# Optimization experiments

Hardware: AMD Instinct MI355X
Metric: run time of the kernel (lower is better)

## Reference

```python
"""Hybrid bidirectional encoder layer: parallel head groups (Fourier mixing + 2-D neighbourhood attention)
sharing one combined input projection and one output projection, followed by a gated MLP with a
centred depthwise convolution over positions. Every sub-layer is modulated adaLN-style by a
per-sequence conditioning vector c. A single final RMSNorm closes the trunk.

Inputs:  x (BATCH, SEQ, D_MODEL) float32, c (BATCH, D_MODEL) float32, plus per-layer parameters
         stacked on a leading DEPTH axis.
Output:  (BATCH, SEQ, D_MODEL)
"""
import math
import jax, jax.numpy as jnp
from jax import lax

D_MODEL = 1024
BATCH = 8
SEQ = 2048
DEPTH = 1

GRID_W = 64
MIX_WIDTH = D_MODEL
FOURIER_WIDTH = MIX_WIDTH // 2
N_FOURIER_GROUPS = 4
FG_DIM = FOURIER_WIDTH // N_FOURIER_GROUPS
NA_WIDTH = MIX_WIDTH - FOURIER_WIDTH
HEAD_DIM = 64
NA_HEADS = NA_WIDTH // HEAD_DIM
WIN_R_MAX = 8
WIN_C = 16
IN_COLS = FOURIER_WIDTH + 3 * NA_WIDTH
D_FF = 2816
CONV_W = 3
N_MOD = 6
EPS = 1e-6
NEG_INF = -1e30


def rms_norm(x, g):
    xf = x.astype(jnp.float32)
    y = xf * lax.rsqrt(jnp.mean(xf * xf, axis=-1, keepdims=True) + EPS)
    return (y * g.astype(jnp.float32)).astype(x.dtype)


def modulate(h, shift, scale):
    return h * (1.0 + scale[:, None, :]) + shift[:, None, :]


def fourier_mix(u, w_four):
    B, S, _ = u.shape
    ug = u.reshape(B, S, N_FOURIER_GROUPS, FG_DIM).astype(jnp.float32)
    f = jnp.fft.fft2(ug, axes=(1, 3), norm="ortho").real.astype(u.dtype)
    y = jnp.einsum("bsgc,gcd->bsgd", f, w_four)
    return y.reshape(B, S, FOURIER_WIDTH)


def neighbourhood_attention(q, k, v, rpb):
    B, S, _ = q.shape
    rows = S // GRID_W
    kr = min(WIN_R_MAX, rows)

    def to_grid(t):
        return t.reshape(B, rows, GRID_W, NA_HEADS, HEAD_DIM).transpose(0, 3, 1, 2, 4)

    qg, kg, vg = to_grid(q), to_grid(k), to_grid(v)

    r = jnp.arange(rows)
    row_start = jnp.clip(r - kr // 2, 0, rows - kr)
    row_idx = row_start[:, None] + jnp.arange(kr)
    kb = jnp.take(kg, row_idx, axis=2)
    vb = jnp.take(vg, row_idx, axis=2)

    cols = jnp.arange(GRID_W)
    col_start = jnp.clip(cols - WIN_C // 2, 0, GRID_W - WIN_C)
    valid = (cols[None, :] >= col_start[:, None]) & (cols[None, :] < col_start[:, None] + WIN_C)

    dr = row_idx - r[:, None]
    dc = jnp.clip(cols[None, :] - cols[:, None], -(WIN_C - 1), WIN_C - 1)
    bias = rpb.astype(jnp.float32)[:, dr + (WIN_R_MAX - 1)]
    bias = bias[..., dc + (WIN_C - 1)]
    bias = jnp.where(valid, bias, NEG_INF).transpose(0, 1, 3, 2, 4)

    scale = 1.0 / math.sqrt(HEAD_DIM)
    s = jnp.einsum("bhrqd,bhrikd->bhrqik", qg, kb).astype(jnp.float32) * scale + bias[None]
    p = jax.nn.softmax(s.reshape(s.shape[:4] + (kr * GRID_W,)), axis=-1)
    p = p.reshape(s.shape).astype(v.dtype)
    o = jnp.einsum("bhrqik,bhrikd->bhrqd", p, vb)
    return o.transpose(0, 2, 3, 1, 4).reshape(B, S, NA_WIDTH)


def dwconv_centred(u, w, b):
    up = jnp.pad(u, ((0, 0), (1, 1), (0, 0)))
    return up[:, :-2] * w[0] + up[:, 1:-1] * w[1] + up[:, 2:] * w[2] + b


def setup_inputs(seed: int = 0) -> dict:
    key = jax.random.key(seed)
    ks = jax.random.split(key, 20)
    L, D = DEPTH, D_MODEL
    nrm = jax.random.normal
    return {
        "x": nrm(ks[0], (BATCH, SEQ, D), jnp.float32),
        "c": nrm(ks[1], (BATCH, D), jnp.float32),
        "w_ada": nrm(ks[2], (L, D, N_MOD * D), jnp.float32) * (0.5 * D ** -0.5),
        "b_ada": nrm(ks[3], (L, N_MOD * D), jnp.float32) * 0.02,
        "g_mix": 1.0 + 0.02 * nrm(ks[4], (L, D), jnp.float32),
        "w_in": nrm(ks[5], (L, D, IN_COLS), jnp.float32) * D ** -0.5,
        "w_four": nrm(ks[6], (L, N_FOURIER_GROUPS, FG_DIM, FG_DIM), jnp.float32) * FG_DIM ** -0.5,
        "rpb": nrm(ks[7], (L, NA_HEADS, 2 * WIN_R_MAX - 1, 2 * WIN_C - 1), jnp.float32) * 0.1,
        "g_four_out": 1.0 + 0.02 * nrm(ks[8], (L, FOURIER_WIDTH), jnp.float32),
        "g_na_out": 1.0 + 0.02 * nrm(ks[9], (L, NA_WIDTH), jnp.float32),
        "w_out": nrm(ks[10], (L, MIX_WIDTH, D), jnp.float32) * MIX_WIDTH ** -0.5,
        "g_ffn": 1.0 + 0.02 * nrm(ks[11], (L, D), jnp.float32),
        "w_up": nrm(ks[12], (L, D, 2 * D_FF), jnp.float32) * D ** -0.5,
        "conv_w": nrm(ks[13], (L, CONV_W, 2 * D_FF), jnp.float32) * CONV_W ** -0.5,
        "conv_b": nrm(ks[14], (L, 2 * D_FF), jnp.float32) * 0.02,
        "w_down": nrm(ks[15], (L, D_FF, D), jnp.float32) * D_FF ** -0.5,
        "g_final": 1.0 + 0.02 * nrm(ks[16], (D,), jnp.float32),
    }


def reference(x, c, w_ada, b_ada, g_mix, w_in, w_four, rpb, g_four_out, g_na_out, w_out,
              g_ffn, w_up, conv_w, conv_b, w_down, g_final):
    D = D_MODEL
    cs = jax.nn.silu(c)
    for l in range(DEPTH):
        mod = cs @ w_ada[l] + b_ada[l]
        sh1, sc1, gt1, sh2, sc2, gt2 = [mod[:, i * D:(i + 1) * D] for i in range(N_MOD)]

        h = modulate(rms_norm(x, g_mix[l]), sh1, sc1)
        proj = h @ w_in[l]
        u_f = proj[..., :FOURIER_WIDTH]
        q = proj[..., FOURIER_WIDTH:FOURIER_WIDTH + NA_WIDTH]
        k = proj[..., FOURIER_WIDTH + NA_WIDTH:FOURIER_WIDTH + 2 * NA_WIDTH]
        v = proj[..., FOURIER_WIDTH + 2 * NA_WIDTH:]
        y_f = rms_norm(fourier_mix(u_f, w_four[l]), g_four_out[l])
        y_na = rms_norm(neighbourhood_attention(q, k, v, rpb[l]), g_na_out[l])
        y = jnp.concatenate([y_f, y_na], axis=-1) @ w_out[l]
        x = x + gt1[:, None, :] * y

        h2 = modulate(rms_norm(x, g_ffn[l]), sh2, sc2)
        up = dwconv_centred(h2 @ w_up[l], conv_w[l], conv_b[l])
        a = jax.nn.silu(up[..., :D_FF]) * up[..., D_FF:]
        x = x + gt2[:, None, :] * (a @ w_down[l])
    return rms_norm(x, g_final)
```

## Files before the change

### kernel.hip

```cpp
#include <hip/hip_runtime.h>
#include <hip/hip_cooperative_groups.h>
#include <cstdio>
namespace cg = cooperative_groups;

#ifndef REPEAT_MASK
#define REPEAT_MASK 0
#endif
#ifndef MK_PER_PHASE
#define MK_PER_PHASE 0
#endif

#define LAS __attribute__((address_space(3)))
typedef unsigned short bf16_t;
typedef short bf16x8 __attribute__((ext_vector_type(8)));
typedef float f32x4 __attribute__((ext_vector_type(4)));
typedef float f32x2 __attribute__((ext_vector_type(2)));
typedef unsigned u32x4 __attribute__((ext_vector_type(4)));
typedef unsigned u32x2 __attribute__((ext_vector_type(2)));

constexpr int DM = 1024, NBATCH = 8, SEQ = 2048, NTOK = NBATCH * SEQ, DFF = 2816, NMOD = 6 * DM;
constexpr float EPS = 1e-6f;
constexpr int NTHREADS = 512, NWAVES = 8;
constexpr int LDS_STAGE = 131072, LDS_EXTRA = 20480, LDS_BYTES = LDS_STAGE + LDS_EXTRA;

constexpr size_t MiB = 1u << 20;
constexpr size_t WS_MOD = 0;
constexpr size_t WS_BAR = 512 * 1024;
constexpr size_t WS_SSQ1 = 1 * MiB;
constexpr size_t WS_SSQ2 = 2 * MiB;
constexpr size_t WS_WQK = 3 * MiB;
constexpr size_t WS_WA = 5 * MiB;
constexpr size_t WS_WOUT = 8 * MiB;
constexpr size_t WS_WUP = 10 * MiB;
constexpr size_t WS_WDN = 21 * MiB;
constexpr size_t WS_CS = 27 * MiB;
constexpr size_t WS_H = 43 * MiB;
constexpr size_t WS_VT = 75 * MiB;
constexpr size_t WS_QK = 107 * MiB;
constexpr size_t WS_VTA = 139 * MiB;
constexpr size_t WS_PQ = 155 * MiB;
constexpr size_t WS_YCAT = 187 * MiB;
constexpr size_t WS_A = 75 * MiB;
constexpr size_t WS_SIDE = 163 * MiB;
constexpr size_t WS_HE = 220 * MiB;
constexpr size_t WS_HO = 236 * MiB;
constexpr size_t WS_END = 252 * MiB;

struct Params {
    const float *x, *c, *w_ada, *b_ada, *g_mix, *w_in, *w_four, *rpb, *g_four_out, *g_na_out, *w_out, *g_ffn, *w_up, *conv_w, *conv_b, *w_down, *g_final;
    float* out; unsigned char* ws;
    int ph_lo, ph_hi;
};

__device__ __forceinline__ unsigned cvt_pk_bf16(float lo, float hi) { unsigned r; asm volatile("v_cvt_pk_bf16_f32 %0, %1, %2" : "=v"(r) : "v"(lo), "v"(hi)); return r; }
__device__ __forceinline__ float bf_lo(unsigned w) { return __uint_as_float(w << 16); }
__device__ __forceinline__ float bf_hi(unsigned w) { return __uint_as_float(w & 0xffff0000u); }
__device__ __forceinline__ float wave_sum(float v) {
#pragma unroll
    for (int o = 1; o < 64; o <<= 1) v += __shfl_xor(v, o);
    return v;
}
__device__ __forceinline__ float silu_f(float v) { return v * __builtin_amdgcn_rcpf(1.0f + __expf(-v)); }
template <int CTRL> __device__ __forceinline__ float dpp_f(float v) {
    return __builtin_bit_cast(float, __builtin_amdgcn_mov_dpp(__builtin_bit_cast(int, v), CTRL, 0xF, 0xF, true));
}

#define XB_TMO      128
#define XB_XCNT(j)  (256  + 64 * (j))
#define XB_XSUB(j)  (1280 + 64 * (j))
#define XB_XGEN(j)  (2304 + 64 * (j))
#define XB_TOP      3328
#define XB_TOPGEN   3392
#define XCD_BAR_WORDS 3456
#define XB_SPIN_CAP (1u << 20)
__device__ __forceinline__ unsigned xb_ld(unsigned* p)              { return __hip_atomic_load(p, __ATOMIC_RELAXED, __HIP_MEMORY_SCOPE_AGENT); }
__device__ __forceinline__ unsigned xb_add(unsigned* p, unsigned v) { return __hip_atomic_fetch_add(p, v, __ATOMIC_RELAXED, __HIP_MEMORY_SCOPE_AGENT); }
__device__ __forceinline__ unsigned xb_xcc_id() { return (unsigned)__builtin_amdgcn_s_getreg((3 << 11) | 20) & 0xFu; }
#define XB_SPIN(cond, bar) do { unsigned _sp = 0; while (cond) { __builtin_amdgcn_s_sleep(1); \
    if ((++_sp & 255u) == 0u) { if (xb_ld(&(bar)[XB_TMO])) break; if (_sp > XB_SPIN_CAP) { atomicAdd(&(bar)[XB_TMO], 1u); break; } } } } while (0)
struct XcdBarrier { unsigned* bar; unsigned x; volatile LAS unsigned* st; };
__device__ __forceinline__ XcdBarrier xcd_barrier_post(unsigned* bar, volatile LAS unsigned* st) {
    XcdBarrier b; b.bar = bar; b.x = xb_xcc_id(); b.st = st;
    if (threadIdx.x == 0) (void)xb_add(&bar[XB_XCNT(b.x)], 1u);
    return b;
}
__device__ __forceinline__ void xcd_barrier_complete(unsigned* bar, unsigned x, unsigned& nloc, unsigned& nx) {
    const unsigned G = gridDim.x * gridDim.y * gridDim.z;
    unsigned sum, cnt, mine, sp = 0u;
    for (;;) {
        sum = 0u; cnt = 0u; mine = 0u;
#pragma unroll
        for (unsigned j = 0; j < 16; ++j) { const unsigned c = xb_ld(&bar[XB_XCNT(j)]); sum += c; cnt += (c > 0u) ? 1u : 0u; mine = (j == x) ? c : mine; }
        if (sum == G) break;
        __builtin_amdgcn_s_sleep(1);
        if ((++sp & 255u) == 0u) { if (xb_ld(&bar[XB_TMO])) break; if (sp > XB_SPIN_CAP) { atomicAdd(&bar[XB_TMO], 1u); break; } }
    }
    nloc = mine > 0u ? mine : 1u; nx = cnt > 0u ? cnt : 1u;
}
__device__ __forceinline__ void xcd_barrier(const XcdBarrier& b) {
    asm volatile("s_waitcnt vmcnt(0)" ::: "memory");
    __syncthreads();
    if (threadIdx.x == 0) {
        unsigned* bar = b.bar;
        __builtin_amdgcn_s_waitcnt(0);
        unsigned nloc = b.st[0], nx = b.st[1];
        if (nloc == 0u) { xcd_barrier_complete(bar, b.x, nloc, nx); b.st[0] = nloc; b.st[1] = nx; }
        const unsigned old = xb_add(&bar[XB_XSUB(b.x)], 1u);
        const unsigned gen = old / nloc;
        if (old + 1u == (gen + 1u) * nloc) {
            __builtin_amdgcn_fence(__ATOMIC_RELEASE, "agent");
            asm volatile("s_waitcnt vmcnt(0)" ::: "memory");
            const unsigned og = xb_add(&bar[XB_TOP], 1u);
            const unsigned tg = og / nx;
            if (og + 1u == (tg + 1u) * nx) xb_add(&bar[XB_TOPGEN], 1u);
            else XB_SPIN(xb_ld(&bar[XB_TOPGEN]) == tg, bar);
            __builtin_amdgcn_fence(__ATOMIC_ACQUIRE, "agent");
            xb_add(&bar[XB_XGEN(b.x)], 1u);
            asm volatile("s_waitcnt vmcnt(0)" ::: "memory");
        } else {
            XB_SPIN(xb_ld(&bar[XB_XGEN(b.x)]) == gen, bar);
            __builtin_amdgcn_fence(__ATOMIC_ACQUIRE, "agent");
            asm volatile("s_waitcnt vmcnt(0)" ::: "memory");
        }
    }
    __syncthreads();
}

namespace pg8 {
constexpr int BM = 256, BK = 64, HALF = 128, HTB = HALF * BK * 2, NXCD = 8, WGM = 8;
__device__ __forceinline__ int lds_byte(int r, int c) { const int st = (r >> 4) * 2 + (c >> 5), rr = r & 15, cc = c & 31, ob = rr * 64 + cc * 2; return st * 1024 + (ob ^ (((ob >> 9) & 1) << 5)); }
__device__ __forceinline__ void stage_rc(int b, int& R, int& C) { const int st = b / 1024, sb = b % 1024, swz = sb ^ (((sb >> 9) & 1) << 5); R = (st >> 1) * 16 + swz / 64; C = (st & 1) * 32 + (swz % 64) / 2; }
__device__ __forceinline__ int perm32(int rho) { const int n = rho >> 4, i = rho & 15; return 8 * (i >> 2) + 4 * n + (i & 3); }

struct Unit { const char* pa; const char* pb; char* po; float* sp; int rp, RS, CS; int pm, pn; };

__device__ __forceinline__ void tile_map(int wgid, int nM, int nN, int& pm, int& pn) {
    const int nwg = nM * nN;
    { const int q = nwg / NXCD, r = nwg % NXCD, xcd = wgid % NXCD, off = wgid / NXCD; wgid = (xcd < r ? xcd * (q + 1) : r * (q + 1) + (xcd - r) * q) + off; }
    const int nig = WGM * nN, gid = wgid / nig, fm = gid * WGM, gsz = (nM - fm) < WGM ? (nM - fm) : WGM;
    pm = fm + ((wgid % nig) % gsz); pn = (wgid % nig) / gsz;
}

template <class Epi, class Sched>
__device__ __forceinline__ void gemm_phase(LAS unsigned char* lds, const int K, const Sched& S, const Epi& E) {
    const int tid = threadIdx.x, wid = __builtin_amdgcn_readfirstlane(tid >> 6), lane = tid & 63, wr = wid >> 2, wc = wid & 3, fr = lane & 15, fq = lane >> 4;
    const int nt = K / BK;
    unsigned voffA[2], voffB[2];
#pragma unroll
    for (int i = 0; i < 2; ++i) { int R, C; stage_rc(tid * 16 + i * 8192, R, C); const int Rb = Epi::PERM ? ((R & ~31) + perm32(R & 31)) : R;
        voffA[i] = (unsigned)(R * K + C) * 2u; voffB[i] = (unsigned)(Rb * K + C) * 2u; }
    const size_t kstep = (size_t)(BK * 2);
    const size_t hstep = (size_t)HALF * K * 2;
    const unsigned ldsw = (unsigned)wid * 1024u;
    const int aoff = lds_byte(wr * 64 + fr, fq * 8), boff = lds_byte(wc * 32 + fr, fq * 8);
#define PG8_SA(b, h) (((b) * 2 + (h)) * HTB)
#define PG8_SB(b, h) ((4 + (b) * 2 + (h)) * HTB)
#define PG8_STAGE(bufoff, gbase, voff) do { _Pragma("unroll") for (int _i = 0; _i < 2; ++_i) \
        __builtin_amdgcn_global_load_lds((const unsigned*)((const char*)(gbase) + (voff)[_i]), (LAS unsigned*)(lds + (bufoff) + ldsw + _i * 8192), 16, 0, 0); } while (0)
#define PG8_LDA(dst, b, h) do { _Pragma("unroll") for (int m = 0; m < 4; ++m) _Pragma("unroll") for (int k = 0; k < 2; ++k) dst[m][k] = *(const LAS bf16x8*)(lds + PG8_SA(b, h) + aoff + m * 2048 + k * 1024); } while (0)
#define PG8_LDB(dst, b, h) do { _Pragma("unroll") for (int n = 0; n < 2; ++n) _Pragma("unroll") for (int k = 0; k < 2; ++k) dst[n][k] = *(const LAS bf16x8*)(lds + PG8_SB(b, h) + boff + n * 2048 + k * 1024); } while (0)
#define PG8_MMA(ai, bj, At, Bt) do { __builtin_amdgcn_s_setprio(1); _Pragma("unroll") for (int m = 0; m < 4; ++m) _Pragma("unroll") for (int n = 0; n < 2; ++n) _Pragma("unroll") for (int k = 0; k < 2; ++k) \
        acc[ai][bj][m][n] = __builtin_amdgcn_mfma_f32_16x16x32_bf16(Bt[n][k], At[m][k], acc[ai][bj][m][n], 0, 0, 0); __builtin_amdgcn_s_setprio(0); } while (0)
#define PG8_WAIT_V(n) asm volatile("s_waitcnt vmcnt(" #n ")" ::: "memory")
#define PG8_WAIT_L(n) asm volatile("s_waitcnt lgkmcnt(" #n ")" ::: "memory")
#define PG8_BAR __builtin_amdgcn_s_barrier()
#define PG8_SCHED __builtin_amdgcn_sched_barrier(0)
    Unit cur, nxt; int ui = 0;
    if (!S.next(0, cur)) return;
    f32x4 acc[2][2][4][2];
#pragma unroll
    for (int a = 0; a < 2; ++a)
#pragma unroll
        for (int b = 0; b < 2; ++b)
#pragma unroll
            for (int m = 0; m < 4; ++m)
#pragma unroll
                for (int n = 0; n < 2; ++n) acc[a][b][m][n] = (f32x4){0.f, 0.f, 0.f, 0.f};
    bf16x8 At[4][2], B0[2][2], B1[2][2];
    const char* cA = cur.pa; const char* cB = cur.pb;
    PG8_STAGE(PG8_SB(0, 0), cB, voffB); PG8_STAGE(PG8_SA(0, 0), cA, voffA); PG8_STAGE(PG8_SB(0, 1), cB + hstep, voffB); PG8_STAGE(PG8_SA(0, 1), cA + hstep, voffA);
    if (wr == 1) PG8_BAR;
    PG8_WAIT_V(4); PG8_BAR;
    PG8_STAGE(PG8_SB(1, 0), cB + kstep, voffB); PG8_STAGE(PG8_SA(1, 0), cA + kstep, voffA); PG8_STAGE(PG8_SB(1, 1), cB + hstep + kstep, voffB);
    PG8_WAIT_V(6); PG8_BAR;
    for (;;) {
        const bool has_next = S.next(ui + 1, nxt);
        const char* nA = has_next ? nxt.pa : cA; const char* nB = has_next ? nxt.pb : cB;
        for (int t = 0; t < nt; t += 2) {
            const bool last = (t == nt - 2);
            const char* a1 = cA + (size_t)(t + 1) * kstep;
            const char* a2 = last ? nA : cA + (size_t)(t + 2) * kstep; const char* b2 = last ? nB : cB + (size_t)(t + 2) * kstep;
            const char* a3 = a2 + kstep; const char* b3 = b2 + kstep;
            PG8_LDB(B0, 0, 0); PG8_SCHED; PG8_LDA(At, 0, 0); PG8_STAGE(PG8_SA(1, 1), a1 + hstep, voffA);
            PG8_WAIT_L(8); PG8_BAR; PG8_WAIT_L(0); PG8_MMA(0, 0, At, B0); PG8_BAR; PG8_SCHED;
            PG8_LDB(B1, 0, 1); PG8_STAGE(PG8_SB(0, 0), b2, voffB);
            PG8_BAR; PG8_WAIT_L(0); PG8_MMA(0, 1, At, B1); PG8_BAR;
            PG8_LDA(At, 0, 1); PG8_STAGE(PG8_SA(0, 0), a2, voffA);
            PG8_BAR; PG8_WAIT_L(0); PG8_MMA(1, 0, At, B0); PG8_BAR; PG8_SCHED;
            PG8_STAGE(PG8_SB(0, 1), b2 + hstep, voffB);
            PG8_WAIT_V(6); PG8_BAR; PG8_MMA(1, 1, At, B1); PG8_BAR;
            PG8_LDB(B0, 1, 0); PG8_SCHED; PG8_LDA(At, 1, 0); PG8_STAGE(PG8_SA(0, 1), a2 + hstep, voffA);
            PG8_WAIT_L(8); PG8_BAR; PG8_WAIT_L(0); PG8_MMA(0, 0, At, B0); PG8_BAR; PG8_SCHED;
            PG8_LDB(B1, 1, 1); PG8_STAGE(PG8_SB(1, 0), b3, voffB);
            PG8_BAR; PG8_WAIT_L(0); PG8_MMA(0, 1, At, B1); PG8_BAR;
            PG8_LDA(At, 1, 1); PG8_STAGE(PG8_SA(1, 0), a3, voffA);
            PG8_BAR; PG8_WAIT_L(0); PG8_MMA(1, 0, At, B0); PG8_BAR; PG8_SCHED;
            PG8_STAGE(PG8_SB(1, 1), b3 + hstep, voffB);
            PG8_WAIT_V(6); PG8_BAR; PG8_MMA(1, 1, At, B1); PG8_BAR;
        }
        if constexpr (!Epi::AFTER_DRAIN) E(acc, cur, wr, wc, fr, fq);
        if (!has_next) break;
#pragma unroll
        for (int a = 0; a < 2; ++a)
#pragma unroll
            for (int b = 0; b < 2; ++b)
#pragma unroll
                for (int m = 0; m < 4; ++m)
#pragma unroll
                    for (int n = 0; n < 2; ++n) acc[a][b][m][n] = (f32x4){0.f, 0.f, 0.f, 0.f};
        cur = nxt; cA = nA; cB = nB; ++ui;
    }
    PG8_WAIT_V(0);
    if (wr == 0) PG8_BAR;
    PG8_BAR;
    if constexpr (Epi::AFTER_DRAIN) E.fused(acc, cur, wr, wc, fr, fq, lds, wid, lane);
#undef PG8_SA
#undef PG8_SB
#undef PG8_STAGE
#undef PG8_LDA
#undef PG8_LDB
#undef PG8_MMA
#undef PG8_WAIT_V
#undef PG8_WAIT_L
#undef PG8_BAR
#undef PG8_SCHED
}

struct EpiTileBf16 {
    static constexpr bool PERM = true, AFTER_DRAIN = false;
    __device__ __forceinline__ void operator()(const f32x4 (&acc)[2][2][4][2], const Unit& u, int wr, int wc, int fr, int fq) const {
        bf16_t* base = (bf16_t*)u.po + (size_t)wr * u.RS + (size_t)fr * u.rp + (size_t)(wc >> 1) * u.CS + (wc & 1) * 32 + 8 * fq;
#pragma unroll
        for (int ai = 0; ai < 2; ++ai)
#pragma unroll
            for (int m = 0; m < 4; ++m) { bf16_t* rowp = base + (size_t)(2 * ai) * u.RS + (size_t)(m * 16) * u.rp;
#pragma unroll
                for (int bj = 0; bj < 2; ++bj) { const f32x4 v0 = acc[ai][bj][m][0], v1 = acc[ai][bj][m][1];
                    u32x4 w; w.x = cvt_pk_bf16(v0[0], v0[1]); w.y = cvt_pk_bf16(v0[2], v0[3]); w.z = cvt_pk_bf16(v1[0], v1[1]); w.w = cvt_pk_bf16(v1[2], v1[3]);
                    *(u32x4*)(rowp + (size_t)(2 * bj) * u.CS) = w; } }
        if (u.sp) {
#pragma unroll
            for (int ai = 0; ai < 2; ++ai)
#pragma unroll
                for (int m = 0; m < 4; ++m) { float s = 0.f;
#pragma unroll
                    for (int bj = 0; bj < 2; ++bj)
#pragma unroll
                        for (int n = 0; n < 2; ++n) { const f32x4 v = acc[ai][bj][m][n]; s += (v[0] - v[1]) + (v[2] - v[3]); }
                    s += __shfl_xor(s, 16); s += __shfl_xor(s, 32);
                    if (fq == 0) u.sp[(size_t)(ai * HALF + wr * 64 + m * 16 + fr) * 32 + wc] = s; }
        }
    }
};
struct EpiResid {
    static constexpr bool PERM = false, AFTER_DRAIN = false;
    const float* base; float* out; const float* gate; float* ssq;
    __device__ __forceinline__ void operator()(const f32x4 (&acc)[2][2][4][2], const Unit& u, int wr, int wc, int fr, int fq) const {
        const int row0 = u.pm * BM + wr * 64 + fr, col0 = u.pn * BM + wc * 32 + 4 * fq, b = u.pm >> 3;
        f32x4 gv[2][2];
#pragma unroll
        for (int bj = 0; bj < 2; ++bj)
#pragma unroll
            for (int n = 0; n < 2; ++n) gv[bj][n] = *(const f32x4*)(gate + (size_t)b * NMOD + col0 + bj * HALF + n * 16);
#pragma unroll
        for (int ai = 0; ai < 2; ++ai)
#pragma unroll
// ... 320 lines not shown
    if (what & 4) for (int u = hidx * NTHREADS + tid; u < 2048 * 128; u += nh * NTHREADS) { const int kp = u >> 7, s0 = (u & 127) * 8, k = kp & 1023; float v[8];
#pragma unroll
        for (int j = 0; j < 8; ++j) { const float ang = (float)((k * (s0 + j)) & 2047) * (1.0f / 2048.0f); v[j] = (kp >= 1024 ? __builtin_amdgcn_sinf(ang) : __builtin_amdgcn_cosf(ang)) * 0.022097086912079608f; }
        u32x4 o; o.x = cvt_pk_bf16(v[0], v[1]); o.y = cvt_pk_bf16(v[2], v[3]); o.z = cvt_pk_bf16(v[4], v[5]); o.w = cvt_pk_bf16(v[6], v[7]);
        *(u32x4*)(CS + (size_t)kp * 1024 + s0) = o; }
}

__device__ __forceinline__ void pass_norm_mod(const float* src, const float* ssq, const float* g, const float* mod, int sh_off, int sc_off, bf16_t* dst) {
    constexpr int RW = 4;
    const int lane = threadIdx.x & 63, gw = blockIdx.x * NWAVES + (threadIdx.x >> 6), NGW = gridDim.x * NWAVES;
    if (!ssq && NGW == 2048) {
        const int rowb = gw * 8, b = rowb >> 11;
        f32x4 mul[4], sh[4];
#pragma unroll
        for (int j = 0; j < 4; ++j) { const f32x4 gg = ((const f32x4*)g)[lane + 64 * j], sc = ((const f32x4*)(mod + (size_t)b * NMOD + sc_off))[lane + 64 * j];
            mul[j] = gg * (1.0f + sc); sh[j] = ((const f32x4*)(mod + (size_t)b * NMOD + sh_off))[lane + 64 * j]; }
#pragma unroll
        for (int half = 0; half < 2; ++half) {
            f32x4 v[RW][4];
#pragma unroll
            for (int q = 0; q < RW; ++q) { const f32x4* xr = (const f32x4*)(src + (size_t)(rowb + half * RW + q) * DM) + lane;
#pragma unroll
                for (int j = 0; j < 4; ++j) v[q][j] = xr[64 * j]; }
#pragma unroll
            for (int q = 0; q < RW; ++q) { float t = 0.f;
#pragma unroll
                for (int j = 0; j < 4; ++j) t += (v[q][j][0] * v[q][j][0] + v[q][j][1] * v[q][j][1]) + (v[q][j][2] * v[q][j][2] + v[q][j][3] * v[q][j][3]);
                t = wave_sum(t); const float rstd = 1.0f / sqrtf(t * (1.0f / DM) + EPS);
                u32x2* o8 = (u32x2*)(dst + (size_t)(rowb + half * RW + q) * DM) + lane;
#pragma unroll
                for (int j = 0; j < 4; ++j) { const f32x4 h = (v[q][j] * rstd) * mul[j] + sh[j]; u32x2 w; w.x = cvt_pk_bf16(h[0], h[1]); w.y = cvt_pk_bf16(h[2], h[3]); o8[64 * j] = w; } }
        }
        return;
    }
    for (int row0 = gw; row0 < NTOK; row0 += RW * NGW) {
        f32x4 v[RW][4]; float s[RW];
#pragma unroll
        for (int q = 0; q < RW; ++q) { const int row = min(row0 + q * NGW, NTOK - 1); const f32x4* xr = (const f32x4*)(src + (size_t)row * DM) + lane;
#pragma unroll
            for (int j = 0; j < 4; ++j) v[q][j] = xr[64 * j]; }
#pragma unroll
        for (int q = 0; q < RW; ++q) { const int row = min(row0 + q * NGW, NTOK - 1); float t = 0.f;
#pragma unroll
            for (int j = 0; j < 4; ++j) t += (v[q][j][0] * v[q][j][0] + v[q][j][1] * v[q][j][1]) + (v[q][j][2] * v[q][j][2] + v[q][j][3] * v[q][j][3]);
            if (ssq) { t = ssq[(size_t)row * 16 + (lane & 15)]; t += __shfl_xor(t, 1); t += __shfl_xor(t, 2); t += __shfl_xor(t, 4); t += __shfl_xor(t, 8); }
            else t = wave_sum(t);
            s[q] = 1.0f / sqrtf(t * (1.0f / DM) + EPS); }
#pragma unroll
        for (int q = 0; q < RW; ++q) { const int row = row0 + q * NGW; if (row < NTOK) { const int b = row >> 11;
            const f32x4* g4 = (const f32x4*)g + lane; const f32x4* sh4 = (const f32x4*)(mod + (size_t)b * NMOD + sh_off) + lane; const f32x4* sc4 = (const f32x4*)(mod + (size_t)b * NMOD + sc_off) + lane;
            u32x2* o8 = (u32x2*)(dst + (size_t)row * DM) + lane;
#pragma unroll
            for (int j = 0; j < 4; ++j) { const f32x4 gg = g4[64 * j], sh = sh4[64 * j], sc = sc4[64 * j]; const f32x4 h = (v[q][j] * s[q] * gg) * (1.0f + sc) + sh;
                u32x2 w; w.x = cvt_pk_bf16(h[0], h[1]); w.y = cvt_pk_bf16(h[2], h[3]); o8[64 * j] = w; } } }
    }
}
__device__ __forceinline__ void pass_h_fold(const float* src, const float* g, const float* mod, bf16_t* H, bf16_t* HE, bf16_t* HO) {
    const int vb = (gridDim.x & 7) ? (int)blockIdx.x : (int)((blockIdx.x & 7) * (gridDim.x >> 3) + (blockIdx.x >> 3));
    const int lane = threadIdx.x & 63, gw = vb * NWAVES + (threadIdx.x >> 6), NGW = gridDim.x * NWAVES;
    for (int ch = gw; ch < 2048; ch += NGW) {
        const int b = ch >> 8, sb = (ch & 255) * 4;
        f32x4 mul[4], sh[4];
#pragma unroll
        for (int j = 0; j < 4; ++j) { const f32x4 gg = ((const f32x4*)g)[lane + 64 * j], sc = ((const f32x4*)(mod + (size_t)b * NMOD + DM))[lane + 64 * j];
            mul[j] = gg * (1.0f + sc); sh[j] = ((const f32x4*)(mod + (size_t)b * NMOD))[lane + 64 * j]; }
#pragma unroll
        for (int half = 0; half < 2; ++half) {
            f32x4 v[2][2][4];
#pragma unroll
            for (int q = 0; q < 2; ++q) { const int s = sb + half * 2 + q, pr = (s == 0) ? SEQ / 2 : SEQ - s;
                const f32x4* x0 = (const f32x4*)(src + (size_t)(b * SEQ + s) * DM) + lane; const f32x4* x1 = (const f32x4*)(src + (size_t)(b * SEQ + pr) * DM) + lane;
#pragma unroll
                for (int j = 0; j < 4; ++j) { v[q][0][j] = x0[64 * j]; v[q][1][j] = x1[64 * j]; } }
#pragma unroll
            for (int q = 0; q < 2; ++q) { const int s = sb + half * 2 + q, pr = (s == 0) ? SEQ / 2 : SEQ - s;
                float t0 = 0.f, t1 = 0.f;
#pragma unroll
                for (int j = 0; j < 4; ++j) { const f32x4 a = v[q][0][j], c = v[q][1][j]; t0 += (a[0] * a[0] + a[1] * a[1]) + (a[2] * a[2] + a[3] * a[3]); t1 += (c[0] * c[0] + c[1] * c[1]) + (c[2] * c[2] + c[3] * c[3]); }
                t0 = wave_sum(t0); t1 = wave_sum(t1);
                const float r0 = 1.0f / sqrtf(t0 * (1.0f / DM) + EPS), r1 = 1.0f / sqrtf(t1 * (1.0f / DM) + EPS);
                u32x2* o0 = (u32x2*)(H + (size_t)(b * SEQ + s) * DM) + lane; u32x2* o1 = (u32x2*)(H + (size_t)(b * SEQ + pr) * DM) + lane;
                u32x2* oe = (u32x2*)(HE + (size_t)(b * 1024 + s) * DM) + lane; u32x2* oo = (u32x2*)(HO + (size_t)(b * 1024 + s) * DM) + lane;
#pragma unroll
                for (int j = 0; j < 4; ++j) { const f32x4 h0 = (v[q][0][j] * r0) * mul[j] + sh[j], h1 = (v[q][1][j] * r1) * mul[j] + sh[j];
                    u32x2 w; w.x = cvt_pk_bf16(h0[0], h0[1]); w.y = cvt_pk_bf16(h0[2], h0[3]); o0[64 * j] = w;
                    w.x = cvt_pk_bf16(h1[0], h1[1]); w.y = cvt_pk_bf16(h1[2], h1[3]); o1[64 * j] = w;
                    const f32x4 e = (s == 0) ? h0 : h0 + h1, o = (s == 0) ? (f32x4){0.f, 0.f, 0.f, 0.f} : h0 - h1;
                    w.x = cvt_pk_bf16(e[0], e[1]); w.y = cvt_pk_bf16(e[2], e[3]); oe[64 * j] = w;
                    w.x = cvt_pk_bf16(o[0], o[1]); w.y = cvt_pk_bf16(o[2], o[3]); oo[64 * j] = w; } }
        }
    }
}
__device__ __forceinline__ void pass_xmid(const bf16_t* H, const bf16_t* WA, float* X) {
    const int lane = threadIdx.x & 63, gw = blockIdx.x * NWAVES + (threadIdx.x >> 6), NGW = gridDim.x * NWAVES;
    for (int t = gw; t < NBATCH * 512; t += NGW) { const int b = t >> 9, c = t & 511;
        const u32x4* hp = (const u32x4*)(H + (size_t)(b * SEQ + SEQ / 2) * DM) + lane * 2; const u32x4* wp = (const u32x4*)(WA + (size_t)c * DM) + lane * 2;
        float s = 0.f;
#pragma unroll
        for (int q = 0; q < 2; ++q) { const u32x4 hv = hp[q], wv = wp[q];
#pragma unroll
            for (int j = 0; j < 4; ++j) s += bf_lo(hv[j]) * bf_lo(wv[j]) + bf_hi(hv[j]) * bf_hi(wv[j]); }
        s = wave_sum(s);
        if (lane == 0) X[t] = s; }
}
__device__ __forceinline__ void pass_final(float* xo, const float* ssq, const float* g) {
    const int lane = threadIdx.x & 63, gw = blockIdx.x * NWAVES + (threadIdx.x >> 6), NGW = gridDim.x * NWAVES;
    for (int row = gw; row < NTOK; row += NGW) {
        f32x4* xr = (f32x4*)(xo + (size_t)row * DM) + lane;
        float s = ssq[(size_t)row * 16 + (lane & 15)]; s += __shfl_xor(s, 1); s += __shfl_xor(s, 2); s += __shfl_xor(s, 4); s += __shfl_xor(s, 8);
        const float rstd = 1.0f / sqrtf(s * (1.0f / DM) + EPS);
        const f32x4* g4 = (const f32x4*)g + lane;
#pragma unroll
        for (int j = 0; j < 4; ++j) { const f32x4 v = xr[64 * j]; xr[64 * j] = v * rstd * g4[64 * j]; }
    }
}
__device__ __forceinline__ void combine_row(int row, const float (&y)[8], const float* SSQNA, bf16_t* YCAT, int lane) {
    float s = 0.f;
#pragma unroll
    for (int j = 0; j < 8; ++j) s += y[j] * y[j];
    s = wave_sum(s);
    const float rstd = 1.0f / sqrtf(s * (1.0f / 512.0f) + EPS);
    u32x4 o; o.x = cvt_pk_bf16(y[0] * rstd, y[1] * rstd); o.y = cvt_pk_bf16(y[2] * rstd, y[3] * rstd); o.z = cvt_pk_bf16(y[4] * rstd, y[5] * rstd); o.w = cvt_pk_bf16(y[6] * rstd, y[7] * rstd);
    *(u32x4*)(YCAT + (size_t)row * DM + lane * 8) = o;
    float t = SSQNA[(size_t)row * 8 + (lane & 7)]; t += __shfl_xor(t, 1); t += __shfl_xor(t, 2); t += __shfl_xor(t, 4);
    const float rn = 1.0f / sqrtf(t * (1.0f / 512.0f) + EPS);
    u32x4* ap = (u32x4*)(YCAT + (size_t)row * DM + 512 + lane * 8); const u32x4 aw = *ap; u32x4 ow;
#pragma unroll
    for (int j = 0; j < 4; ++j) ow[j] = cvt_pk_bf16(bf_lo(aw[j]) * rn, bf_hi(aw[j]) * rn);
    *ap = ow;
}
__device__ __forceinline__ void pass_combine(const bf16_t* PQ, const float* SP, const float* XM, const float* SSQNA, bf16_t* YCAT) {
    const int vb = (gridDim.x & 7) ? (int)blockIdx.x : (int)((blockIdx.x & 7) * (gridDim.x >> 3) + (blockIdx.x >> 3));
    const int lane = threadIdx.x & 63, gw = vb * NWAVES + (threadIdx.x >> 6), NGW = gridDim.x * NWAVES;
    for (int pi0 = gw; pi0 < NBATCH * 1024; pi0 += NGW) {
        const int pi = (NGW == 2048) ? gw * 4 + (pi0 - gw) / NGW : pi0;
        const int b = pi >> 10, kk = pi & 1023;
        const u32x4 pw = *(const u32x4*)(PQ + (size_t)kk * 4096 + b * 512 + lane * 8), qw = *(const u32x4*)(PQ + (size_t)(1024 + kk) * 4096 + b * 512 + lane * 8);
        float y1[8], y2[8];
        const f32x4 xa = *(const f32x4*)(XM + b * 512 + lane * 8), xb = *(const f32x4*)(XM + b * 512 + lane * 8 + 4); const float xs = (kk & 1) ? -0.022097086912079608f : 0.022097086912079608f;
        const float xm[8] = {xa[0] * xs, xa[1] * xs, xa[2] * xs, xa[3] * xs, xb[0] * xs, xb[1] * xs, xb[2] * xs, xb[3] * xs};
#pragma unroll
        for (int j = 0; j < 4; ++j) { const float pl = bf_lo(pw[j]) + xm[2 * j], ph = bf_hi(pw[j]) + xm[2 * j + 1], ql = bf_lo(qw[j]), qh = bf_hi(qw[j]); y1[2 * j] = pl - ql; y1[2 * j + 1] = ph - qh; y2[2 * j] = pl + ql; y2[2 * j + 1] = ph + qh; }
        if (kk == 0) {
#pragma unroll
            for (int j = 0; j < 8; ++j) { const f32x4* sp = (const f32x4*)(SP + (size_t)(b * 512 + lane * 8 + j) * 32); f32x4 a = sp[0];
#pragma unroll
                for (int i = 1; i < 4; ++i) a += sp[i];
                y2[j] = ((a[0] + a[1]) + (a[2] + a[3])) * 0.022097086912079608f + xm[j]; }
        }
        combine_row(b * SEQ + kk, y1, SSQNA, YCAT, lane);
        combine_row(b * SEQ + (kk == 0 ? 1024 : SEQ - kk), y2, SSQNA, YCAT, lane);
    }
}
__device__ __forceinline__ void pass_fixup(const bf16_t* side, const float* cw, const float* cb, bf16_t* A) {
    const int total = 512 * (DFF / 4);
    for (int u = blockIdx.x * NTHREADS + threadIdx.x; u < total; u += gridDim.x * NTHREADS) {
        const int ri = u / (DFF / 4), J = (u % (DFF / 4)) * 4, chunk = ri >> 1, bot = ri & 1;
        const bf16_t* sc = side + (size_t)chunk * 4 * (2 * DFF);
        const bf16_t *pp, *pc, *pn; bool hp = true, hn = true; int tok;
        if (!bot) { hp = (chunk & 31) != 0; pp = sc - (2 * DFF); pc = sc; pn = sc + (2 * DFF); tok = chunk * 64; }
        else { hn = (chunk & 31) != 31; pp = sc + 2 * (2 * DFF); pc = sc + 3 * (2 * DFF); pn = sc + 4 * (2 * DFF); tok = chunk * 64 + 63; }
        float up[2][4];
#pragma unroll
        for (int bj = 0; bj < 2; ++bj) {
            const int col = bj * DFF + J;
            u32x2 wp = (u32x2){0u, 0u}, wn = (u32x2){0u, 0u}; if (hp) wp = *(const u32x2*)(pp + col); if (hn) wn = *(const u32x2*)(pn + col); const u32x2 wc2 = *(const u32x2*)(pc + col);
            const f32x4 k0 = *(const f32x4*)(cw + col), k1 = *(const f32x4*)(cw + 2 * DFF + col), k2 = *(const f32x4*)(cw + 4 * DFF + col), kb = *(const f32x4*)(cb + col);
            const float pv[4] = {bf_lo(wp.x), bf_hi(wp.x), bf_lo(wp.y), bf_hi(wp.y)}, cv[4] = {bf_lo(wc2.x), bf_hi(wc2.x), bf_lo(wc2.y), bf_hi(wc2.y)}, nv[4] = {bf_lo(wn.x), bf_hi(wn.x), bf_lo(wn.y), bf_hi(wn.y)};
#pragma unroll
            for (int j = 0; j < 4; ++j) up[bj][j] = k0[j] * pv[j] + k1[j] * cv[j] + k2[j] * nv[j] + kb[j];
        }
        u32x2 w; w.x = cvt_pk_bf16(silu_f(up[0][0]) * up[1][0], silu_f(up[0][1]) * up[1][1]); w.y = cvt_pk_bf16(silu_f(up[0][2]) * up[1][2], silu_f(up[0][3]) * up[1][3]);
        *(u32x2*)(A + (size_t)tok * DFF + J) = w;
    }
}

__device__ __forceinline__ void attn_phase(const Params& p, LAS unsigned char* lds) {
    const int tid = threadIdx.x, lane = tid & 63, w = __builtin_amdgcn_readfirstlane(tid >> 6), fr = lane & 15, fq = lane >> 4;
    LAS unsigned char* Ks = lds;
    LAS unsigned char* Vs = lds + 73728;
    LAS float* rp = (LAS float*)(lds + 147456);
    volatile LAS unsigned* slot = (volatile LAS unsigned*)(lds + 147456 + 2048);
    const bf16_t* QH = (const bf16_t*)(p.ws + WS_QK); const bf16_t* KH = (const bf16_t*)(p.ws + WS_QK + (16u << 20)); const bf16_t* VTA = (const bf16_t*)(p.ws + WS_VTA);
    bf16_t* YCAT = (bf16_t*)(p.ws + WS_YCAT); float* SSQNA = (float*)(p.ws + WS_SSQ1 + 512 * 1024);
    const float sc2 = 0.125f * 1.4426950408889634f;
    unsigned* ctr = (unsigned*)(p.ws + WS_BAR) + 3584;
    const int ri = w >> 2, qb = w & 3, q0 = qb * 16, kc0 = min(max(q0 - 8, 0), 32);
    const int kperm = 8 * (fr >> 2) + (fr & 3);
    for (;;) {
        __syncthreads();
        if (tid == 0) slot[0] = __hip_atomic_fetch_add(ctr, 1u, __ATOMIC_RELAXED, __HIP_MEMORY_SCOPE_AGENT);
        __syncthreads();
        const int item = (int)slot[0];
        if (item >= 1024) break;
        const int b = item >> 7, h = (item >> 4) & 7, r0 = (item & 15) * 2, R0 = min(max(r0 - 4, 0), 24);
        const int r = r0 + ri, rs = min(max(r - 4, 0), 24), j0 = rs - R0;
        const int tq = b * SEQ + r * 64 + q0 + fr;
        const bf16_t* qp = QH + ((size_t)(b * 8 + h) * SEQ + r * 64 + q0 + fr) * 64 + fq * 8;
        const bf16x8 qf0 = *(const bf16x8*)qp, qf1 = *(const bf16x8*)(qp + 32);
        for (int u = tid; u < 465; u += NTHREADS) rp[u] = p.rpb[h * 465 + u] * 1.4426950408889634f;
        { const int t = tid >> 3, c = tid & 7; const unsigned dstk = (unsigned)(t * 128 + ((c ^ (((t >> 1) & 1) | (((t >> 3) & 3) << 1))) << 4)), dstv = (unsigned)(t * 128 + ((c ^ ((t >> 1) & 7)) << 4));
          u32x4 kv[9], vv[9];
#pragma unroll
          for (int j = 0; j < 9; ++j) { const int srow = min(R0 + j, 31);
              kv[j] = *(const u32x4*)(KH + ((size_t)(b * 8 + h) * SEQ + srow * 64 + t) * 64 + c * 8);
              vv[j] = *(const u32x4*)(VTA + ((size_t)((b * 8 + h) * 32 + srow) * 64 + t) * 64 + c * 8); }
#pragma unroll
          for (int j = 0; j < 9; ++j) { *(LAS u32x4*)(Ks + j * 8192 + dstk) = kv[j]; *(LAS u32x4*)(Vs + j * 8192 + dstv) = vv[j]; } }
        __syncthreads();
        f32x4 s[8][2];
#pragma unroll
        for (int i = 0; i < 8; ++i)
#pragma unroll
            for (int t = 0; t < 2; ++t) { const int tok = kc0 + kperm + 4 * t; const LAS unsigned char* kr = Ks + (j0 + i) * 8192 + tok * 128;
                const int fk = ((tok >> 1) & 1) | (((tok >> 3) & 3) << 1);
                const bf16x8 k0 = *(const LAS bf16x8*)(kr + ((fq ^ fk) << 4)), k1 = *(const LAS bf16x8*)(kr + (((4 + fq) ^ fk) << 4));
                f32x4 a = (f32x4){0.f, 0.f, 0.f, 0.f};
                a = __builtin_amdgcn_mfma_f32_16x16x32_bf16(k0, qf0, a, 0, 0, 0); a = __builtin_amdgcn_mfma_f32_16x16x32_bf16(k1, qf1, a, 0, 0, 0); s[i][t] = a; }
        const int qc = q0 + fr, cs0 = min(max(qc - 8, 0), 48);
        float madd[2][4]; int dco[2][4];
#pragma unroll
        for (int t = 0; t < 2; ++t)
#pragma unroll
            for (int j = 0; j < 4; ++j) { const int kc = kc0 + 8 * fq + 4 * t + j; madd[t][j] = ((kc >= cs0) && (kc < cs0 + 16)) ? 0.f : -1e30f; dco[t][j] = min(max(kc - qc, -15), 15); }
        float mx = -1e30f;
#pragma unroll
        for (int i = 0; i < 8; ++i) { const int dr = rs + i - r; const LAS float* rrow = rp + (dr + 7) * 31 + 15;
#pragma unroll
            for (int t = 0; t < 2; ++t)
#pragma unroll
                for (int j = 0; j < 4; ++j) { const float v = (s[i][t][j] * sc2 + rrow[dco[t][j]]) + madd[t][j]; s[i][t][j] = v; mx = fmaxf(mx, v); } }
        mx = fmaxf(mx, __shfl_xor(mx, 16)); mx = fmaxf(mx, __shfl_xor(mx, 32));
        float sum = 0.f;
#pragma unroll
        for (int i = 0; i < 8; ++i)
#pragma unroll
            for (int t = 0; t < 2; ++t)
#pragma unroll
                for (int j = 0; j < 4; ++j) { const float e = __builtin_amdgcn_exp2f(s[i][t][j] - mx); s[i][t][j] = e; sum += e; }
        sum += __shfl_xor(sum, 16); sum += __shfl_xor(sum, 32);
        const float inv = 1.0f / sum;
        f32x4 o[4];
#pragma unroll
        for (int nb = 0; nb < 4; ++nb) o[nb] = (f32x4){0.f, 0.f, 0.f, 0.f};
        const int vc = (kc0 >> 3) + fq;
#pragma unroll
        for (int i = 0; i < 8; ++i) {
            u32x4 pw; pw.x = cvt_pk_bf16(s[i][0][0], s[i][0][1]); pw.y = cvt_pk_bf16(s[i][0][2], s[i][0][3]); pw.z = cvt_pk_bf16(s[i][1][0], s[i][1][1]); pw.w = cvt_pk_bf16(s[i][1][2], s[i][1][3]);
            const bf16x8 pf = __builtin_bit_cast(bf16x8, pw);
#pragma unroll
            for (int nb = 0; nb < 4; ++nb) { const int d = nb * 16 + fr; const bf16x8 va = *(const LAS bf16x8*)(Vs + (j0 + i) * 8192 + d * 128 + ((vc ^ ((d >> 1) & 7)) << 4));
                o[nb] = __builtin_amdgcn_mfma_f32_16x16x32_bf16(va, pf, o[nb], 0, 0, 0); } }
        float q2 = 0.f;
#pragma unroll
        for (int nb = 0; nb < 4; ++nb) { o[nb] = o[nb] * inv; q2 += (o[nb][0] * o[nb][0] + o[nb][1] * o[nb][1]) + (o[nb][2] * o[nb][2] + o[nb][3] * o[nb][3]); }
        q2 += __shfl_xor(q2, 16); q2 += __shfl_xor(q2, 32);
        if (fq == 0) SSQNA[(size_t)tq * 8 + h] = q2;
        bf16_t* op = YCAT + (size_t)tq * DM + 512 + h * 64 + 4 * fq;
#pragma unroll
        for (int nb = 0; nb < 4; ++nb) { u32x2 wv; wv.x = cvt_pk_bf16(o[nb][0], o[nb][1]); wv.y = cvt_pk_bf16(o[nb][2], o[nb][3]); *(u32x2*)(op + nb * 16) = wv; }
    }
    __syncthreads();
}

constexpr int N_PHASES = 11;
__global__ void __launch_bounds__(NTHREADS, 2) fwd_megakernel(Params p) {
    extern __shared__ __attribute__((aligned(16))) unsigned char lds_raw[];
    LAS unsigned char* lds = (LAS unsigned char*)lds_raw;
    volatile LAS unsigned* bst = (volatile LAS unsigned*)(lds + LDS_BYTES - 16);
    const int lo = p.ph_lo, hi = p.ph_hi, G = gridDim.x, cid = blockIdx.x;
    if (threadIdx.x < 4) bst[threadIdx.x] = 0u;
    __syncthreads();
    XcdBarrier bar; bar.bar = (unsigned*)(p.ws + WS_BAR); bar.x = 0; bar.st = bst;
    if (!MK_PER_PHASE) bar = xcd_barrier_post((unsigned*)(p.ws + WS_BAR), bst);
    if (lo < 0) cg::this_grid().sync();
#define IN(k) (lo <= (k) && (k) < hi)
#define REP(k) for (int rep_ = 0; rep_ < 1 + ((REPEAT_MASK >> (k)) & 1); ++rep_)
#define SEAM(k) do { if (IN(k) && IN((k) + 1)) xcd_barrier(bar); } while (0)
    unsigned char* ws = p.ws;
    const float* mod = (const float*)(ws + WS_MOD);

    if (IN(0)) REP(0) p0_prologue(p, lds);
    if (IN(0) && IN(1)) {
        if (threadIdx.x < 64) { unsigned sp = 0; unsigned* mc = (unsigned*)(ws + WS_BAR) + 3712;
            while ((unsigned)__builtin_amdgcn_readfirstlane(__hip_atomic_load(mc, __ATOMIC_RELAXED, __HIP_MEMORY_SCOPE_AGENT)) < 96u) { __builtin_amdgcn_s_sleep(2); if (++sp > (1u << 22)) break; }
            __builtin_amdgcn_fence(__ATOMIC_ACQUIRE, "agent");
            asm volatile("s_waitcnt vmcnt(0)" ::: "memory"); }
        __syncthreads();
    }
    if (IN(1)) REP(1) pass_h_fold(p.x, p.g_mix, mod, (bf16_t*)(ws + WS_H), (bf16_t*)(ws + WS_HE), (bf16_t*)(ws + WS_HO));
    SEAM(1);
    if (IN(2)) { SchedP2 S{(const char*)(ws + WS_H), (const char*)(ws + WS_HE), (const char*)(ws + WS_HO), (const char*)(ws + WS_WQK), (const char*)(ws + WS_WA), (char*)(ws + WS_QK), (char*)(ws + WS_VT), (char*)(ws + WS_VTA), (float*)(ws + WS_SSQ2 + 512 * 1024), G, cid};
        pg8::EpiTileBf16 E; pg8::gemm_phase(lds, DM, S, E);
        late_work(p, lds, cid, G, 4); }
    SEAM(2);
    if (IN(3)) { pass_xmid((const bf16_t*)(ws + WS_H), (const bf16_t*)(ws + WS_WA), (float*)(ws + WS_SSQ2 + 256 * 1024));
        SchedFourier S{(const char*)(ws + WS_CS), (const char*)(ws + WS_VT), (char*)(ws + WS_PQ), G, cid};
        pg8::EpiTileBf16 E; pg8::gemm_phase(lds, 1024, S, E);
        if (G == 256) { if (cid >= 128) late_work(p, lds, cid - 128, 128, 1); } else late_work(p, lds, cid, G, 1);
        attn_phase(p, lds); }
    SEAM(3);
    if (IN(4)) REP(4) pass_combine((const bf16_t*)(ws + WS_PQ), (const float*)(ws + WS_SSQ2 + 512 * 1024), (const float*)(ws + WS_SSQ2 + 256 * 1024), (const float*)(ws + WS_SSQ1 + 512 * 1024), (bf16_t*)(ws + WS_YCAT));
    SEAM(4);
    const bool fuse = (G == 256);
    if (IN(5)) { SchedPlain S{(const char*)(ws + WS_YCAT), (const char*)(ws + WS_WOUT), 64, 4, DM, G, cid};
        if (fuse) { pg8::EpiResidNormMod E{p.x, (bf16_t*)(ws + WS_HE), mod, 2 * DM, 3 * DM, 4 * DM, p.g_ffn, (bf16_t*)(ws + WS_H), pg8::PanelSsq{(float*)(ws + WS_SSQ1), (unsigned*)(ws + WS_BAR + 16384)}}; pg8::gemm_phase(lds, DM, S, E); }
        else { pg8::EpiResid E{p.x, p.out, mod + 2 * DM, (float*)(ws + WS_SSQ1)}; pg8::gemm_phase(lds, DM, S, E); } }
    if (!fuse) SEAM(5);
    if (IN(6) && !fuse) pass_norm_mod(p.out, (const float*)(ws + WS_SSQ1), p.g_ffn, mod, 3 * DM, 4 * DM, (bf16_t*)(ws + WS_H));
    if (fuse) { if (IN(5) && IN(7)) xcd_barrier(bar); } else SEAM(6);
    if (IN(7)) REP(7) { SchedPlain S{(const char*)(ws + WS_H), (const char*)(ws + WS_WUP), 64, 22, DM, G, cid};
        pg8::EpiUp E{(bf16_t*)(ws + WS_A), (bf16_t*)(ws + WS_SIDE), p.conv_w, p.conv_b}; pg8::gemm_phase(lds, DM, S, E);
        if (G == 256) { if (cid >= 128) late_work(p, lds, cid - 128, 128, 2); } else late_work(p, lds, cid, G, 2); }
    SEAM(7);
    if (IN(8)) REP(8) pass_fixup((const bf16_t*)(ws + WS_SIDE), p.conv_w, p.conv_b, (bf16_t*)(ws + WS_A));
    SEAM(8);
    if (REPEAT_MASK & (1 << 20)) { for (int e_ = 0; e_ < 8; ++e_) xcd_barrier(bar); }
    if (IN(9)) { SchedPlain S{(const char*)(ws + WS_A), (const char*)(ws + WS_WDN), 64, 4, DFF, G, cid};
        if (fuse) { pg8::EpiResidNormOut E{(const bf16_t*)(ws + WS_HE), p.out, mod, 5 * DM, p.g_final, pg8::PanelSsq{(float*)(ws + WS_SSQ2), (unsigned*)(ws + WS_BAR + 32768)}}; pg8::gemm_phase(lds, DFF, S, E); }
        else { pg8::EpiResid E{p.out, p.out, mod + 5 * DM, (float*)(ws + WS_SSQ2)}; pg8::gemm_phase(lds, DFF, S, E); } }
    if (!fuse) SEAM(9);
    if (IN(10) && !fuse) pass_final(p.out, (const float*)(ws + WS_SSQ2), p.g_final);
#undef IN
#undef SEAM
}

extern "C" void kernel_launch(void* const* d_in, const int* in_sizes, int n_in, void* d_out, int out_size, void* d_ws, size_t ws_size, hipStream_t stream) {
    static int grid = 0;
    if (grid == 0) {
        int dev = 0, cus = 0, per_cu = 0;
        if (n_in != 17 || ws_size < WS_END) { fprintf(stderr, "kernel_launch: unexpected inputs (n_in %d, ws %zu)\n", n_in, ws_size); grid = -1; return; }
        hipGetDevice(&dev);
        hipDeviceGetAttribute(&cus, hipDeviceAttributeMultiprocessorCount, dev);
        if (hipFuncSetAttribute((const void*)fwd_megakernel, hipFuncAttributeMaxDynamicSharedMemorySize, LDS_BYTES) != hipSuccess) { fprintf(stderr, "kernel_launch: hipFuncSetAttribute failed\n"); grid = -1; return; }
        hipOccupancyMaxActiveBlocksPerMultiprocessor(&per_cu, (const void*)fwd_megakernel, NTHREADS, LDS_BYTES);
        if (per_cu < 1) { fprintf(stderr, "kernel_launch: occupancy query says %d blocks per CU\n", per_cu); per_cu = 1; }
        (void)hipGetLastError();
        grid = cus;
    }
    if (grid < 0) return;
    Params p{};
    const float** f = (const float**)&p;
    for (int i = 0; i < 17; ++i) f[i] = (const float*)d_in[i];
    p.out = (float*)d_out; p.ws = (unsigned char*)d_ws;
    hipMemsetAsync((char*)d_ws + WS_BAR, 0, 49152, stream);
#if MK_PER_PHASE
    for (int ph = 0; ph < N_PHASES; ++ph) { p.ph_lo = ph; p.ph_hi = ph + 1; hipLaunchKernelGGL(fwd_megakernel, dim3(grid), dim3(NTHREADS), LDS_BYTES, stream, p); }
#else
    p.ph_lo = 0; p.ph_hi = N_PHASES;
    void* args[] = {&p};
    hipError_t e = hipLaunchCooperativeKernel((const void*)fwd_megakernel, dim3(grid), dim3(NTHREADS), args, LDS_BYTES, stream);
    if (e != hipSuccess) fprintf(stderr, "cooperative launch failed: %s (grid %d)\n", hipGetErrorString(e), grid);
#endif
}
```

Before: 587.3 us.

## Replace grid-wide seams with per-group barriers and redistribute late work and fixup

Adds a second barrier instance that covers 1/8 of the grid (blocks with the same blockIdx&7) and uses it in place of the full-grid barrier at several phase seams when the grid is 256. The conv fixup pass is partitioned so each group handles only its own 64 row-chunks, and the late work that previously ran after the up-projection is moved into phase 3. The PQ buffer is relocated to avoid an overlap, and the memset grows to cover the new barrier counters. This relies on the data dependencies being contained within each group; if any cross-group dependency exists, it risks a race.

```diff
diff --git a/kernel.hip b/kernel.hip
--- a/kernel.hip
+++ b/kernel.hip
@@ -38,7 +38,7 @@
 constexpr size_t WS_VT = 75 * MiB;
 constexpr size_t WS_QK = 107 * MiB;
 constexpr size_t WS_VTA = 139 * MiB;
-constexpr size_t WS_PQ = 155 * MiB;
+constexpr size_t WS_PQ = 236 * MiB;
 constexpr size_t WS_YCAT = 187 * MiB;
 constexpr size_t WS_A = 75 * MiB;
 constexpr size_t WS_SIDE = 163 * MiB;
@@ -78,14 +78,13 @@
 __device__ __forceinline__ unsigned xb_xcc_id() { return (unsigned)__builtin_amdgcn_s_getreg((3 << 11) | 20) & 0xFu; }
 #define XB_SPIN(cond, bar) do { unsigned _sp = 0; while (cond) { __builtin_amdgcn_s_sleep(1); \
     if ((++_sp & 255u) == 0u) { if (xb_ld(&(bar)[XB_TMO])) break; if (_sp > XB_SPIN_CAP) { atomicAdd(&(bar)[XB_TMO], 1u); break; } } } } while (0)
-struct XcdBarrier { unsigned* bar; unsigned x; volatile LAS unsigned* st; };
-__device__ __forceinline__ XcdBarrier xcd_barrier_post(unsigned* bar, volatile LAS unsigned* st) {
-    XcdBarrier b; b.bar = bar; b.x = xb_xcc_id(); b.st = st;
+struct XcdBarrier { unsigned* bar; unsigned x; volatile LAS unsigned* st; unsigned G; };
+__device__ __forceinline__ XcdBarrier xcd_barrier_post(unsigned* bar, volatile LAS unsigned* st, unsigned G) {
+    XcdBarrier b; b.bar = bar; b.x = xb_xcc_id(); b.st = st; b.G = G;
     if (threadIdx.x == 0) (void)xb_add(&bar[XB_XCNT(b.x)], 1u);
     return b;
 }
-__device__ __forceinline__ void xcd_barrier_complete(unsigned* bar, unsigned x, unsigned& nloc, unsigned& nx) {
-    const unsigned G = gridDim.x * gridDim.y * gridDim.z;
+__device__ __forceinline__ void xcd_barrier_complete(unsigned* bar, unsigned x, unsigned& nloc, unsigned& nx, const unsigned G) {
     unsigned sum, cnt, mine, sp = 0u;
     for (;;) {
         sum = 0u; cnt = 0u; mine = 0u;
@@ -104,7 +103,7 @@
         unsigned* bar = b.bar;
         __builtin_amdgcn_s_waitcnt(0);
         unsigned nloc = b.st[0], nx = b.st[1];
-        if (nloc == 0u) { xcd_barrier_complete(bar, b.x, nloc, nx); b.st[0] = nloc; b.st[1] = nx; }
+        if (nloc == 0u) { xcd_barrier_complete(bar, b.x, nloc, nx, b.G); b.st[0] = nloc; b.st[1] = nx; }
         const unsigned old = xb_add(&bar[XB_XSUB(b.x)], 1u);
         const unsigned gen = old / nloc;
         if (old + 1u == (gen + 1u) * nloc) {
@@ -122,6 +121,22 @@
             __builtin_amdgcn_fence(__ATOMIC_ACQUIRE, "agent");
             asm volatile("s_waitcnt vmcnt(0)" ::: "memory");
         }
+    }
+    __syncthreads();
+}
+
+__device__ __forceinline__ void group_barrier(unsigned* ctr, unsigned& gen, unsigned nmemb) {
+    asm volatile("s_waitcnt vmcnt(0)" ::: "memory");
+    __syncthreads();
+    ++gen;
+    if (threadIdx.x == 0) {
+        __builtin_amdgcn_fence(__ATOMIC_RELEASE, "agent");
+        asm volatile("s_waitcnt vmcnt(0)" ::: "memory");
+        (void)xb_add(ctr, 1u);
+        const unsigned target = gen * nmemb; unsigned sp = 0;
+        while (xb_ld(ctr) < target) { __builtin_amdgcn_s_sleep(1); if (++sp > (1u << 22)) break; }
+        __builtin_amdgcn_fence(__ATOMIC_ACQUIRE, "agent");
+        asm volatile("s_waitcnt vmcnt(0)" ::: "memory");
     }
     __syncthreads();
 }
@@ -748,10 +763,10 @@
         combine_row(b * SEQ + (kk == 0 ? 1024 : SEQ - kk), y2, SSQNA, YCAT, lane);
     }
 }
-__device__ __forceinline__ void pass_fixup(const bf16_t* side, const float* cw, const float* cb, bf16_t* A) {
-    const int total = 512 * (DFF / 4);
-    for (int u = blockIdx.x * NTHREADS + threadIdx.x; u < total; u += gridDim.x * NTHREADS) {
-        const int ri = u / (DFF / 4), J = (u % (DFF / 4)) * 4, chunk = ri >> 1, bot = ri & 1;
+__device__ __forceinline__ void pass_fixup(const bf16_t* side, const float* cw, const float* cb, bf16_t* A, int ri0, int nri, int widx, int nw) {
+    const int total = nri * (DFF / 4);
+    for (int u = widx * NTHREADS + threadIdx.x; u < total; u += nw * NTHREADS) {
+        const int ri = ri0 + u / (DFF / 4), J = (u % (DFF / 4)) * 4, chunk = ri >> 1, bot = ri & 1;
         const bf16_t* sc = side + (size_t)chunk * 4 * (2 * DFF);
         const bf16_t *pp, *pc, *pn; bool hp = true, hn = true; int tok;
         if (!bot) { hp = (chunk & 31) != 0; pp = sc - (2 * DFF); pc = sc; pn = sc + (2 * DFF); tok = chunk * 64; }
@@ -867,8 +882,10 @@
     const int lo = p.ph_lo, hi = p.ph_hi, G = gridDim.x, cid = blockIdx.x;
     if (threadIdx.x < 4) bst[threadIdx.x] = 0u;
     __syncthreads();
-    XcdBarrier bar; bar.bar = (unsigned*)(p.ws + WS_BAR); bar.x = 0; bar.st = bst;
-    if (!MK_PER_PHASE) bar = xcd_barrier_post((unsigned*)(p.ws + WS_BAR), bst);
+    XcdBarrier bar; bar.bar = (unsigned*)(p.ws + WS_BAR); bar.x = 0; bar.st = bst; bar.G = gridDim.x;
+    if (!MK_PER_PHASE) bar = xcd_barrier_post((unsigned*)(p.ws + WS_BAR), bst, gridDim.x);
+    XcdBarrier gbar; gbar.bar = (unsigned*)(p.ws + WS_BAR + 65536 + 16384 * (blockIdx.x & 7)); gbar.x = 0; gbar.st = bst + 2; gbar.G = gridDim.x >> 3;
+    if (!MK_PER_PHASE && gridDim.x == 256) gbar = xcd_barrier_post(gbar.bar, bst + 2, gridDim.x >> 3);
     if (lo < 0) cg::this_grid().sync();
 #define IN(k) (lo <= (k) && (k) < hi)
 #define REP(k) for (int rep_ = 0; rep_ < 1 + ((REPEAT_MASK >> (k)) & 1); ++rep_)
@@ -893,24 +910,26 @@
     if (IN(3)) { pass_xmid((const bf16_t*)(ws + WS_H), (const bf16_t*)(ws + WS_WA), (float*)(ws + WS_SSQ2 + 256 * 1024));
         SchedFourier S{(const char*)(ws + WS_CS), (const char*)(ws + WS_VT), (char*)(ws + WS_PQ), G, cid};
         pg8::EpiTileBf16 E; pg8::gemm_phase(lds, 1024, S, E);
-        if (G == 256) { if (cid >= 128) late_work(p, lds, cid - 128, 128, 1); } else late_work(p, lds, cid, G, 1);
+        if (G == 256) { if (cid >= 128) late_work(p, lds, cid - 128, 128, 3); } else late_work(p, lds, cid, G, 3);
         attn_phase(p, lds); }
     SEAM(3);
     if (IN(4)) REP(4) pass_combine((const bf16_t*)(ws + WS_PQ), (const float*)(ws + WS_SSQ2 + 512 * 1024), (const float*)(ws + WS_SSQ2 + 256 * 1024), (const float*)(ws + WS_SSQ1 + 512 * 1024), (bf16_t*)(ws + WS_YCAT));
-    SEAM(4);
     const bool fuse = (G == 256);
+#define GSEAM(k, k2) do { if (IN(k) && IN(k2)) { if (fuse) xcd_barrier(gbar); else xcd_barrier(bar); } } while (0)
+    GSEAM(4, 5);
     if (IN(5)) { SchedPlain S{(const char*)(ws + WS_YCAT), (const char*)(ws + WS_WOUT), 64, 4, DM, G, cid};
         if (fuse) { pg8::EpiResidNormMod E{p.x, (bf16_t*)(ws + WS_HE), mod, 2 * DM, 3 * DM, 4 * DM, p.g_ffn, (bf16_t*)(ws + WS_H), pg8::PanelSsq{(float*)(ws + WS_SSQ1), (unsigned*)(ws + WS_BAR + 16384)}}; pg8::gemm_phase(lds, DM, S, E); }
         else { pg8::EpiResid E{p.x, p.out, mod + 2 * DM, (float*)(ws + WS_SSQ1)}; pg8::gemm_phase(lds, DM, S, E); } }
     if (!fuse) SEAM(5);
     if (IN(6) && !fuse) pass_norm_mod(p.out, (const float*)(ws + WS_SSQ1), p.g_ffn, mod, 3 * DM, 4 * DM, (bf16_t*)(ws + WS_H));
-    if (fuse) { if (IN(5) && IN(7)) xcd_barrier(bar); } else SEAM(6);
+    if (fuse) GSEAM(5, 7); else SEAM(6);
     if (IN(7)) REP(7) { SchedPlain S{(const char*)(ws + WS_H), (const char*)(ws + WS_WUP), 64, 22, DM, G, cid};
         pg8::EpiUp E{(bf16_t*)(ws + WS_A), (bf16_t*)(ws + WS_SIDE), p.conv_w, p.conv_b}; pg8::gemm_phase(lds, DM, S, E);
-        if (G == 256) { if (cid >= 128) late_work(p, lds, cid - 128, 128, 2); } else late_work(p, lds, cid, G, 2); }
-    SEAM(7);
-    if (IN(8)) REP(8) pass_fixup((const bf16_t*)(ws + WS_SIDE), p.conv_w, p.conv_b, (bf16_t*)(ws + WS_A));
-    SEAM(8);
+        }
+    GSEAM(7, 8);
+    if (IN(8)) { if (fuse) pass_fixup((const bf16_t*)(ws + WS_SIDE), p.conv_w, p.conv_b, (bf16_t*)(ws + WS_A), 64 * (cid & 7), 64, cid >> 3, G >> 3);
+        else pass_fixup((const bf16_t*)(ws + WS_SIDE), p.conv_w, p.conv_b, (bf16_t*)(ws + WS_A), 0, 512, cid, G); }
+    GSEAM(8, 9);
     if (REPEAT_MASK & (1 << 20)) { for (int e_ = 0; e_ < 8; ++e_) xcd_barrier(bar); }
     if (IN(9)) { SchedPlain S{(const char*)(ws + WS_A), (const char*)(ws + WS_WDN), 64, 4, DFF, G, cid};
         if (fuse) { pg8::EpiResidNormOut E{(const bf16_t*)(ws + WS_HE), p.out, mod, 5 * DM, p.g_final, pg8::PanelSsq{(float*)(ws + WS_SSQ2), (unsigned*)(ws + WS_BAR + 32768)}}; pg8::gemm_phase(lds, DFF, S, E); }
@@ -919,6 +938,7 @@
     if (IN(10) && !fuse) pass_final(p.out, (const float*)(ws + WS_SSQ2), p.g_final);
 #undef IN
 #undef SEAM
+#undef GSEAM
 }
 
 extern "C" void kernel_launch(void* const* d_in, const int* in_sizes, int n_in, void* d_out, int out_size, void* d_ws, size_t ws_size, hipStream_t stream) {
@@ -939,7 +959,7 @@
     const float** f = (const float**)&p;
     for (int i = 0; i < 17; ++i) f[i] = (const float*)d_in[i];
     p.out = (float*)d_out; p.ws = (unsigned char*)d_ws;
-    hipMemsetAsync((char*)d_ws + WS_BAR, 0, 49152, stream);
+    hipMemsetAsync((char*)d_ws + WS_BAR, 0, 196608, stream);
 #if MK_PER_PHASE
     for (int ph = 0; ph < N_PHASES; ++ph) { p.ph_lo = ph; p.ph_hi = ph + 1; hipLaunchKernelGGL(fwd_megakernel, dim3(grid), dim3(NTHREADS), LDS_BYTES, stream, p); }
 #else
```

Result: no change. 585.4 us (-0.3%).
